# Kernel optimization log

Measured on AMD Instinct MI355X. Metric: run time of the kernel, lower is better.

Reference implementation:

```python
"""One post-norm (DeepNorm) hybrid decoder layer with two parallel causal token mixers.

The mixers are multi-head latent attention (DeepSeek-V3 style: low-rank q and kv latents plus
a decoupled rotary key) and differential attention (Diff-Transformer style). They read the same
residual-stream input and share ONE combined input projection, whose columns also hold the two
per-channel branch gates. Each branch is projected to D_MODEL, the branches are merged by sigmoid
gates, and ONE output projection follows. Then x <- LayerNorm(alpha*x + mixer(x)) and
x <- LayerNorm(alpha*x + SwiGLU(x)).

Inputs: x (BATCH, SEQ, D_MODEL) float32 and per-layer weights stacked on a leading DEPTH axis.
Output: (BATCH, SEQ, D_MODEL).
"""
import math
import jax, jax.numpy as jnp
from jax import lax
import numpy as np

D_MODEL = 2048
BATCH = 2
SEQ = 4096
DEPTH = 1

MLA_HEADS = 8
MLA_Q_RANK = 512
MLA_KV_RANK = 512
MLA_NOPE_DIM = 128
MLA_ROPE_DIM = 64
MLA_V_DIM = 128
DIFF_HEADS = 8
DIFF_QK_DIM = 64
DIFF_V_DIM = 2 * DIFF_QK_DIM
D_FF = -(-8 * D_MODEL // (3 * 256)) * 256
ROPE_THETA = 10000.0
Q_BLOCK = 128
ALPHA = (2 * DEPTH) ** 0.25
BETA = (8 * DEPTH) ** -0.25
RMS_EPS = 1e-6
SUBLN_EPS = 1e-5
LN_EPS = 1e-5

IN_SIZES = (
    MLA_Q_RANK,
    MLA_KV_RANK,
    MLA_ROPE_DIM,
    DIFF_HEADS * 2 * DIFF_QK_DIM,
    DIFF_HEADS * 2 * DIFF_QK_DIM,
    DIFF_HEADS * DIFF_V_DIM,
    D_MODEL,
    D_MODEL,
)
IN_WIDTH = sum(IN_SIZES)


def _rms_norm(x, g, eps):
    xf = x.astype(jnp.float32)
    y = xf * lax.rsqrt(jnp.mean(xf * xf, axis=-1, keepdims=True) + eps)
    return (y * g.astype(jnp.float32)).astype(x.dtype)


def _layer_norm(x, g, b):
    xf = x.astype(jnp.float32)
    mu = jnp.mean(xf, axis=-1, keepdims=True)
    xc = xf - mu
    var = jnp.mean(xc * xc, axis=-1, keepdims=True)
    y = xc * lax.rsqrt(var + LN_EPS) * g.astype(jnp.float32) + b.astype(jnp.float32)
    return y.astype(x.dtype)


def _rope_tables(seq, dim):
    inv_freq = 1.0 / (ROPE_THETA ** (jnp.arange(0, dim, 2, dtype=jnp.float32) / dim))
    ang = jnp.arange(seq, dtype=jnp.float32)[:, None] * inv_freq[None, :]
    return jnp.cos(ang), jnp.sin(ang)


def _apply_rope(x, cos, sin):
    xf = x.astype(jnp.float32)
    x1, x2 = jnp.split(xf, 2, axis=-1)
    shape = (1, cos.shape[0]) + (1,) * (x.ndim - 3) + (cos.shape[1],)
    c = cos.reshape(shape)
    s = sin.reshape(shape)
    return jnp.concatenate([x1 * c - x2 * s, x2 * c + x1 * s], axis=-1).astype(x.dtype)


def _causal_multimap_attention(q, k, v, coef, scale):
    """q, k: (B, S, H, M, Dk) with M softmax maps per head; v: (B, S, H, Dv); coef: (M,).
    out[t] = sum_{s<=t} (sum_m coef[m] * softmax_s(scale * q_m[t].k_m[s])) v[s].
    Swept over blocks of Q_BLOCK query rows with a causal mask."""
    B, S, H, M, Dk = q.shape
    Dv = v.shape[-1]
    nb = S // Q_BLOCK
    q_blocks = jnp.moveaxis(q.reshape(B, nb, Q_BLOCK, H, M, Dk), 1, 0)
    k_pos = jnp.arange(S)
    coef32 = coef.astype(jnp.float32)

    def block(args):
        qb, i = args
        s = jnp.einsum('bqhmd,bkhmd->bhmqk', qb, k,
                       preferred_element_type=jnp.float32) * scale
        q_pos = i * Q_BLOCK + jnp.arange(Q_BLOCK)
        causal = k_pos[None, :] <= q_pos[:, None]
        s = jnp.where(causal, s, -jnp.inf)
        p = jax.nn.softmax(s, axis=-1)
        w = jnp.einsum('bhmqk,m->bhqk', p, coef32)
        o = jnp.einsum('bhqk,bkhd->bqhd', w.astype(v.dtype), v,
                       preferred_element_type=jnp.float32)
        return o.astype(v.dtype)

    out = lax.map(block, (q_blocks, jnp.arange(nb)))
    return jnp.moveaxis(out, 0, 1).reshape(B, S, H, Dv)


def _mla_branch(c_q, c_kv, k_rope, q_norm_g, w_uq, kv_norm_g, w_ukv, cos, sin):
    B, S, _ = c_q.shape
    q = (_rms_norm(c_q, q_norm_g, RMS_EPS) @ w_uq).reshape(B, S, MLA_HEADS, MLA_NOPE_DIM + MLA_ROPE_DIM)
    q_nope, q_pe = jnp.split(q, [MLA_NOPE_DIM], axis=-1)
    q_pe = _apply_rope(q_pe, cos, sin)
    kv = (_rms_norm(c_kv, kv_norm_g, RMS_EPS) @ w_ukv).reshape(B, S, MLA_HEADS, MLA_NOPE_DIM + MLA_V_DIM)
    k_nope, v = jnp.split(kv, [MLA_NOPE_DIM], axis=-1)
    k_pe = _apply_rope(k_rope, cos, sin)
    k_pe = jnp.broadcast_to(k_pe[:, :, None, :], (B, S, MLA_HEADS, MLA_ROPE_DIM))
    q_full = jnp.concatenate([q_nope, q_pe], axis=-1)[:, :, :, None, :]
    k_full = jnp.concatenate([k_nope, k_pe], axis=-1)[:, :, :, None, :]
    scale = (MLA_NOPE_DIM + MLA_ROPE_DIM) ** -0.5
    out = _causal_multimap_attention(q_full, k_full, v, jnp.ones((1,), jnp.float32), scale)
    return out.reshape(B, S, MLA_HEADS * MLA_V_DIM)


def _diff_branch(dq, dk, dv, lq1, lk1, lq2, lk2, subln_g, lambda_init, cos, sin):
    B, S, _ = dq.shape
    q = _apply_rope(dq.reshape(B, S, DIFF_HEADS, 2, DIFF_QK_DIM), cos, sin)
    k = _apply_rope(dk.reshape(B, S, DIFF_HEADS, 2, DIFF_QK_DIM), cos, sin)
    v = dv.reshape(B, S, DIFF_HEADS, DIFF_V_DIM)
    lam = (jnp.exp(jnp.sum(lq1.astype(jnp.float32) * lk1.astype(jnp.float32)))
           - jnp.exp(jnp.sum(lq2.astype(jnp.float32) * lk2.astype(jnp.float32)))
           + lambda_init)
    coef = jnp.stack([jnp.ones_like(lam), -lam])
    out = _causal_multimap_attention(q, k, v, coef, DIFF_QK_DIM ** -0.5)
    out = _rms_norm(out, subln_g, SUBLN_EPS) * (1.0 - lambda_init)
    return out.reshape(B, S, DIFF_HEADS * DIFF_V_DIM)


def setup_inputs(seed: int = 0) -> dict:
    key = jax.random.key(seed)
    ks = jax.random.split(key, 20)
    f32 = jnp.float32

    def nrm(k, shape, scale):
        return jax.random.normal(k, shape, f32) * scale

    def gain(k, shape):
        return 1.0 + 0.02 * jax.random.normal(k, shape, f32)

    L = DEPTH
    mla_out = MLA_HEADS * MLA_V_DIM
    diff_out = DIFF_HEADS * DIFF_V_DIM
    return {
        'x': jax.random.normal(ks[0], (BATCH, SEQ, D_MODEL), f32),
        'w_in': nrm(ks[1], (L, D_MODEL, IN_WIDTH), D_MODEL ** -0.5),
        'mla_q_norm': gain(ks[2], (L, MLA_Q_RANK)),
        'mla_w_uq': nrm(ks[3], (L, MLA_Q_RANK, MLA_HEADS * (MLA_NOPE_DIM + MLA_ROPE_DIM)), MLA_Q_RANK ** -0.5),
        'mla_kv_norm': gain(ks[4], (L, MLA_KV_RANK)),
        'mla_w_ukv': nrm(ks[5], (L, MLA_KV_RANK, MLA_HEADS * (MLA_NOPE_DIM + MLA_V_DIM)), MLA_KV_RANK ** -0.5),
        'diff_lambda_q1': nrm(ks[6], (L, DIFF_QK_DIM), 0.1),
        'diff_lambda_k1': nrm(ks[7], (L, DIFF_QK_DIM), 0.1),
        'diff_lambda_q2': nrm(ks[8], (L, DIFF_QK_DIM), 0.1),
        'diff_lambda_k2': nrm(ks[9], (L, DIFF_QK_DIM), 0.1),
        'diff_subln': gain(ks[10], (L, DIFF_V_DIM)),
        'w_branch_a': nrm(ks[11], (L, mla_out, D_MODEL), BETA * mla_out ** -0.5),
        'w_branch_b': nrm(ks[12], (L, diff_out, D_MODEL), BETA * diff_out ** -0.5),
        'w_out': nrm(ks[13], (L, D_MODEL, D_MODEL), BETA * D_MODEL ** -0.5),
        'ln1_g': gain(ks[14], (L, D_MODEL)),
        'ln1_b': nrm(ks[15], (L, D_MODEL), 0.02),
        'w_ffn_in': nrm(ks[16], (L, D_MODEL, 2 * D_FF), D_MODEL ** -0.5),
        'w_ffn_down': nrm(ks[17], (L, D_FF, D_MODEL), BETA * D_FF ** -0.5),
        'ln2_g': gain(ks[18], (L, D_MODEL)),
        'ln2_b': nrm(ks[19], (L, D_MODEL), 0.02),
    }


def reference(x, w_in, mla_q_norm, mla_w_uq, mla_kv_norm, mla_w_ukv,
              diff_lambda_q1, diff_lambda_k1, diff_lambda_q2, diff_lambda_k2, diff_subln,
              w_branch_a, w_branch_b, w_out, ln1_g, ln1_b,
              w_ffn_in, w_ffn_down, ln2_g, ln2_b):
    S = x.shape[1]
    cos_a, sin_a = _rope_tables(S, MLA_ROPE_DIM)
    cos_b, sin_b = _rope_tables(S, DIFF_QK_DIM)
    split_at = np.cumsum(IN_SIZES)[:-1].tolist()
    h = x
    for l in range(DEPTH):
        lambda_init = 0.8 - 0.6 * math.exp(-0.3 * l)
        proj = h @ w_in[l]
        c_q, c_kv, k_rope, dq, dk, dv, g_a, g_b = jnp.split(proj, split_at, axis=-1)
        y_a = _mla_branch(c_q, c_kv, k_rope, mla_q_norm[l], mla_w_uq[l],
                          mla_kv_norm[l], mla_w_ukv[l], cos_a, sin_a) @ w_branch_a[l]
        y_b = _diff_branch(dq, dk, dv, diff_lambda_q1[l], diff_lambda_k1[l],
                           diff_lambda_q2[l], diff_lambda_k2[l], diff_subln[l],
                           lambda_init, cos_b, sin_b) @ w_branch_b[l]
        mixed = (jax.nn.sigmoid(g_a) * y_a + jax.nn.sigmoid(g_b) * y_b) @ w_out[l]
        h = _layer_norm(ALPHA * h + mixed, ln1_g[l], ln1_b[l])
        gate, up = jnp.split(h @ w_ffn_in[l], 2, axis=-1)
        ffn = (jax.nn.silu(gate) * up) @ w_ffn_down[l]
        h = _layer_norm(ALPHA * h + ffn, ln2_g[l], ln2_b[l])
    return h
```

## Files before the change

kernel.hip:

```cpp
#include <hip/hip_runtime.h>
#include <hip/hip_cooperative_groups.h>
#include <cstdio>
#include <cstdint>
#include <cmath>
namespace cg = cooperative_groups;

#define LAS __attribute__((address_space(3)))
typedef unsigned short bf16_t;
typedef short bf16x8 __attribute__((ext_vector_type(8)));
typedef float f32x4 __attribute__((ext_vector_type(4)));
typedef float f32x2 __attribute__((ext_vector_type(2)));
typedef float f32x16 __attribute__((ext_vector_type(16)));
typedef unsigned u32x4 __attribute__((ext_vector_type(4)));
typedef unsigned u32x2 __attribute__((ext_vector_type(2)));

constexpr int T = 8192, SEQ = 4096, DM = 2048, DFF = 5632, INW = 8256;
constexpr float ALPHA = 1.189207115002721f;
constexpr float LOG2E = 1.4426950408889634f;
constexpr float QS_MLA = 0.07216878364870322f * LOG2E;
constexpr float QS_DIF = 0.125f * LOG2E;
constexpr int NWAVES = 8, NTHR = 512;
constexpr int LDS_BYTES = 131072 + 64;

constexpr size_t MiB = 1u << 20;
constexpr size_t WS_ROPE = 1 * MiB;
constexpr size_t WS_SSQ = 2 * MiB, WS_SSKV = 2 * MiB + 512 * 1024;
constexpr size_t WS_WIN = 4 * MiB;
constexpr size_t WS_WDV = 33 * MiB;
constexpr size_t WS_WUQ = 37 * MiB;
constexpr size_t WS_WUK = 39 * MiB;
constexpr size_t WS_WUV = 40 * MiB;
constexpr size_t WS_WBA = 41 * MiB, WS_WBB = 45 * MiB;
constexpr size_t WS_WOUT = 49 * MiB;
constexpr size_t WS_WFI = 57 * MiB;
constexpr size_t WS_WFD = 101 * MiB;
constexpr size_t WS_XB = 124 * MiB;
constexpr size_t WS_MLAO = 124 * MiB, WS_DIFO = 140 * MiB;
constexpr size_t WS_H1B = 124 * MiB;
constexpr size_t WS_CQ = 156 * MiB, WS_CKV = 164 * MiB;
constexpr size_t WS_QD = 172 * MiB, WS_KD = 188 * MiB, WS_VDT = 204 * MiB;
constexpr size_t WS_QM = 220 * MiB, WS_KM = 244 * MiB, WS_VMT = 268 * MiB;
constexpr size_t WS_GA = 284 * MiB, WS_GB = 316 * MiB;
constexpr size_t WS_TMP = 172 * MiB;
constexpr size_t WS_MIX = 236 * MiB;
constexpr size_t WS_PRE = 284 * MiB;
constexpr size_t WS_H1 = 172 * MiB;
constexpr size_t WS_ACT = 172 * MiB;
constexpr size_t WS_END = 352 * MiB;

struct Params {
    const float* x; const float* w_in; const float* qn; const float* w_uq; const float* kvn; const float* w_ukv;
    const float* lq1; const float* lk1; const float* lq2; const float* lk2; const float* subln;
    const float* w_ba; const float* w_bb; const float* w_out; const float* ln1g; const float* ln1b;
    const float* w_fi; const float* w_fd; const float* ln2g; const float* ln2b;
    float* out; unsigned char* ws;
    float inv_freq[32];
    int ph_lo, ph_hi;
};

typedef __bf16 bf16x2_t __attribute__((ext_vector_type(2)));
__device__ __forceinline__ unsigned cvt_pk_bf16(float lo, float hi) { f32x2 v = {lo, hi}; bf16x2_t b = __builtin_convertvector(v, bf16x2_t); return __builtin_bit_cast(unsigned, b); }
__device__ __forceinline__ u32x4 pack8(f32x4 a, f32x4 b) { u32x4 w; w.x = cvt_pk_bf16(a[0], a[1]); w.y = cvt_pk_bf16(a[2], a[3]); w.z = cvt_pk_bf16(b[0], b[1]); w.w = cvt_pk_bf16(b[2], b[3]); return w; }
__device__ __forceinline__ void unpack8(u32x4 w, f32x4& a, f32x4& b) {
    a[0] = __uint_as_float(w.x << 16); a[1] = __uint_as_float(w.x & 0xffff0000u); a[2] = __uint_as_float(w.y << 16); a[3] = __uint_as_float(w.y & 0xffff0000u);
    b[0] = __uint_as_float(w.z << 16); b[1] = __uint_as_float(w.z & 0xffff0000u); b[2] = __uint_as_float(w.w << 16); b[3] = __uint_as_float(w.w & 0xffff0000u); }
__device__ __forceinline__ float sigmoidf_(float v) { return __builtin_amdgcn_rcpf(1.0f + __builtin_amdgcn_exp2f(-v * LOG2E)); }
__device__ __forceinline__ f32x4 rope4(f32x4 v, f32x4 cs) { f32x4 o; o[0] = v[0] * cs[0] - v[1] * cs[1]; o[1] = v[1] * cs[0] + v[0] * cs[1]; o[2] = v[2] * cs[2] - v[3] * cs[3]; o[3] = v[3] * cs[2] + v[2] * cs[3]; return o; }

namespace pg8 {
constexpr int BM = 256, BK = 64, HALF = 128, HTB = HALF * BK * 2, STAGE_BYTES = 8 * HTB, NXCD = 8;
__host__ __device__ __forceinline__ int lds_byte(int r, int c) { const int st = (r >> 4) * 2 + (c >> 5), rr = r & 15, cc = c & 31, ob = rr * 64 + cc * 2; return st * 1024 + (ob ^ (((ob >> 9) & 1) << 5)); }
__host__ __device__ __forceinline__ void stage_rc(int b, int& R, int& C) { const int st = b / 1024, sb = b % 1024, swz = sb ^ (((sb >> 9) & 1) << 5); R = (st >> 1) * 16 + swz / 64; C = (st & 1) * 32 + (swz % 64) / 2; }
__host__ __device__ __forceinline__ int perm32(int rho) { const int n = rho >> 4, i = rho & 15; return 8 * (i >> 2) + 4 * n + (i & 3); }

struct Unit { int pm, pn, sel; const char* a; const char* b; };

struct SegOrder {
    const bf16_t *A0, *B0, *A1, *B1, *A2, *B2; int nM0, nN0, nM1, nN1, nM2, nN2; int nwg, G, c, K;
    __device__ __forceinline__ void init(int K_, int G_, int c_) { K = K_; G = G_; c = c_; nwg = nM0 * nN0 + nM1 * nN1 + nM2 * nN2; }
    __device__ __forceinline__ bool next(int i, Unit& u) const {
        const long L = (long)i * G + c; if (L >= nwg) return false;
        int wgid = (int)L; { const int q = nwg / NXCD, r = nwg % NXCD, xcd = wgid % NXCD, off = wgid / NXCD; wgid = (xcd < r ? xcd * (q + 1) : r * (q + 1) + (xcd - r) * q) + off; }
        int nM = nM0, nN = nN0, sel = 0; uintptr_t pa = (uintptr_t)A0, pb = (uintptr_t)B0;
        if (wgid >= nM0 * nN0) { wgid -= nM0 * nN0; nM = nM1; nN = nN1; sel = 1; pa = (uintptr_t)A1; pb = (uintptr_t)B1;
            if (wgid >= nM1 * nN1) { wgid -= nM1 * nN1; nM = nM2; nN = nN2; sel = 2; pa = (uintptr_t)A2; pb = (uintptr_t)B2; } }
        const int nig = 8 * nN, gid = wgid / nig, fm = gid * 8, gsz = (nM - fm) < 8 ? (nM - fm) : 8;
        u.pm = fm + ((wgid % nig) % gsz); u.pn = (wgid % nig) / gsz; u.sel = sel;
        u.a = (const char*)(pa + (size_t)u.pm * BM * K * 2); u.b = (const char*)(pb + (size_t)u.pn * BM * K * 2); return true;
    }
    __device__ __forceinline__ const char* A(const Unit& u) const { return u.a; }
// ... 354 lines not shown
      for (int i = gt; i < SEQ * 32; i += NGT) { const int pos = i >> 5, k = i & 31; const float ang = (float)pos * p.inv_freq[k];
          double rev = (double)ang * 0.15915494309189535; rev -= floor(rev); const float rv = (float)rev;
          rt[2 * i] = __builtin_amdgcn_cosf(rv); rt[2 * i + 1] = __builtin_amdgcn_sinf(rv); } }
}

__device__ __forceinline__ float wave_sum(float v) {
#pragma unroll
    for (int o = 1; o < 64; o <<= 1) v += __shfl_xor(v, o);
    return v;
}
template <bool BF> __device__ __forceinline__ void ln_rows(const float* in, const float* g, const float* b, float* outf, bf16_t* outb, int wid, int lane) {
    const int gw = blockIdx.x * NWAVES + wid, NGW = gridDim.x * NWAVES;
    for (int row = gw; row < T; row += NGW) {
        const f32x4* xr = (const f32x4*)(in + (size_t)row * DM) + 2 * lane;
        f32x4 v[8]; float s = 0.f;
#pragma unroll
        for (int j = 0; j < 4; ++j) { v[2 * j] = xr[128 * j]; v[2 * j + 1] = xr[128 * j + 1]; }
#pragma unroll
        for (int j = 0; j < 8; ++j) s += (v[j][0] + v[j][1]) + (v[j][2] + v[j][3]);
        const float mean = wave_sum(s) * (1.f / DM); float s2 = 0.f;
#pragma unroll
        for (int j = 0; j < 8; ++j) { v[j] = v[j] - mean; s2 += (v[j][0] * v[j][0] + v[j][1] * v[j][1]) + (v[j][2] * v[j][2] + v[j][3] * v[j][3]); }
        const float rstd = 1.0f / sqrtf(wave_sum(s2) * (1.f / DM) + 1e-5f);
#pragma unroll
        for (int j = 0; j < 4; ++j) { const int c = 512 * j + 8 * lane;
            const f32x4 g0 = *(const f32x4*)(g + c), g1 = *(const f32x4*)(g + c + 4), b0 = *(const f32x4*)(b + c), b1 = *(const f32x4*)(b + c + 4);
            const f32x4 y0 = v[2 * j] * rstd * g0 + b0, y1 = v[2 * j + 1] * rstd * g1 + b1;
            if (BF) *(u32x4*)(outb + (size_t)row * DM + c) = pack8(y0, y1);
            else { *(f32x4*)(outf + (size_t)row * DM + c) = y0; *(f32x4*)(outf + (size_t)row * DM + c + 4) = y1; } }
        if (BF && lane == 0) { outf[2 * row] = mean; outf[2 * row + 1] = rstd; }
    }
}

template <int DQK>
__device__ __forceinline__ void attn_pass(const bf16_t* __restrict__ Qg, int qstride, const bf16_t* __restrict__ Kg, int kstride, const bf16_t* __restrict__ Vt,
                                          int q0, LAS unsigned char* lds, f32x16 (&o)[4], int tid_in, int wid, int lane_in) {
    int tid = tid_in; asm volatile("" : "+v"(tid)); const int lane = tid & 63; (void)lane_in;
    constexpr int KROWB = DQK * 2 + 16, VROWB = 144, KBUF = 64 * KROWB, VBUF = 128 * VROWB, STAGE = KBUF + VBUF;
    constexpr int KCH = DQK / 8, NKL = (64 * KCH) / NTHR, ND = DQK / 16;
    static_assert(2 * STAGE <= LDS_BYTES && (64 * KCH) % NTHR == 0, "attention LDS");
    const int r32 = lane & 31, hi = lane >> 5;
    const int NT = (q0 + 256) >> 6;
    bf16x8 qf[ND];
    { const bf16_t* qrow = Qg + (size_t)(q0 + 32 * wid + r32) * qstride + 8 * hi;
#pragma unroll
      for (int dd = 0; dd < ND; ++dd) qf[dd] = *(const bf16x8*)(qrow + 16 * dd); }
    u32x4 kreg[NKL], vreg[2];
    unsigned kog[NKL], kol[NKL], vog[2], vol[2];
#pragma unroll
    for (int i = 0; i < NKL; ++i) { const int ch = tid + NTHR * i, kr = ch / KCH, kc = ch % KCH; kog[i] = (unsigned)(kr * kstride + kc * 8) * 2u; kol[i] = (unsigned)(kr * KROWB + kc * 16); }
#pragma unroll
    for (int i = 0; i < 2; ++i) { const int ch = tid + NTHR * i; vog[i] = (unsigned)((ch >> 3) * 4096 + (ch & 7) * 8) * 2u; vol[i] = (unsigned)(KBUF + (ch >> 3) * VROWB + (ch & 7) * 16); }
#define ATT_LOAD(j) do { const char* kb_ = (const char*)Kg + (size_t)(64 * (j)) * kstride * 2; const char* vb_ = (const char*)Vt + (size_t)(64 * (j)) * 2; \
        _Pragma("unroll") for (int i = 0; i < NKL; ++i) kreg[i] = *(const u32x4*)(kb_ + kog[i]); \
        _Pragma("unroll") for (int i = 0; i < 2; ++i) vreg[i] = *(const u32x4*)(vb_ + vog[i]); } while (0)
#define ATT_STORE(buf) do { LAS unsigned char* base_ = lds + (buf) * STAGE; \
        _Pragma("unroll") for (int i = 0; i < NKL; ++i) *(LAS u32x4*)(base_ + kol[i]) = kreg[i]; \
        _Pragma("unroll") for (int i = 0; i < 2; ++i) *(LAS u32x4*)(base_ + vol[i]) = vreg[i]; } while (0)
    float mrun = -INFINITY, lrun = 0.f;
#pragma unroll
    for (int d0 = 0; d0 < 4; ++d0)
#pragma unroll
        for (int r = 0; r < 16; ++r) o[d0][r] = 0.f;
    const int prow = ((r32 & ~12) | ((r32 & 4) << 1) | ((r32 & 8) >> 1));
    const int koff = prow * KROWB + 16 * hi, voff = KBUF + r32 * VROWB + 16 * hi;
    const int qg = q0 + 32 * wid + r32, qmaxw = q0 + 32 * wid + 31;
    ATT_LOAD(0); ATT_STORE(0); __syncthreads();
    for (int j = 0; j < NT; ++j) {
        if (j + 1 < NT) ATT_LOAD(j + 1);
        if (64 * j <= qmaxw) {
            LAS unsigned char* base = lds + (j & 1) * STAGE;
            f32x16 s0, s1;
#pragma unroll
            for (int r = 0; r < 16; ++r) { s0[r] = 0.f; s1[r] = 0.f; }
#pragma unroll
            for (int dd = 0; dd < ND; ++dd) {
                const bf16x8 k0 = *(const LAS bf16x8*)(base + koff + 32 * dd), k1 = *(const LAS bf16x8*)(base + koff + 32 * KROWB + 32 * dd);
                s0 = __builtin_amdgcn_mfma_f32_32x32x16_bf16(k0, qf[dd], s0, 0, 0, 0);
                s1 = __builtin_amdgcn_mfma_f32_32x32x16_bf16(k1, qf[dd], s1, 0, 0, 0);
            }
            __builtin_amdgcn_sched_group_barrier(0x100, 2, 0);
#pragma unroll
            for (int dd = 0; dd < ND - 1; ++dd) { __builtin_amdgcn_sched_group_barrier(0x100, 2, 0); __builtin_amdgcn_sched_group_barrier(0x008, 2, 0); }
            __builtin_amdgcn_sched_group_barrier(0x008, 2, 0);
            __builtin_amdgcn_sched_barrier(0);
            if (j >= NT - 4) { const int kb = 64 * j + 8 * hi;
#pragma unroll
                for (int r = 0; r < 16; ++r) { const int kv = kb + 16 * (r >> 3) + (r & 7); if (kv > qg) s0[r] = -INFINITY; if (kv + 32 > qg) s1[r] = -INFINITY; } }
            float mx = fmaxf(s0[0], s1[0]);
#pragma unroll
            for (int r = 1; r < 16; ++r) mx = fmaxf(mx, fmaxf(s0[r], s1[r]));
            mx = fmaxf(mx, __shfl_xor(mx, 32));
            if (__any(mx > mrun + 8.0f)) {
                const float mnew = fmaxf(mrun, mx), al = __builtin_amdgcn_exp2f(mrun - mnew); mrun = mnew; lrun *= al;
#pragma unroll
                for (int d0 = 0; d0 < 4; ++d0)
#pragma unroll
                    for (int r = 0; r < 16; ++r) o[d0][r] *= al;
            }
            float ps = 0.f;
#pragma unroll
            for (int r = 0; r < 16; ++r) { s0[r] = __builtin_amdgcn_exp2f(s0[r] - mrun); s1[r] = __builtin_amdgcn_exp2f(s1[r] - mrun); ps += s0[r] + s1[r]; }
            lrun += ps;
            bf16x8 pk[4];
            { u32x4 w;
              w.x = cvt_pk_bf16(s0[0], s0[1]); w.y = cvt_pk_bf16(s0[2], s0[3]); w.z = cvt_pk_bf16(s0[4], s0[5]); w.w = cvt_pk_bf16(s0[6], s0[7]); pk[0] = __builtin_bit_cast(bf16x8, w);
              w.x = cvt_pk_bf16(s0[8], s0[9]); w.y = cvt_pk_bf16(s0[10], s0[11]); w.z = cvt_pk_bf16(s0[12], s0[13]); w.w = cvt_pk_bf16(s0[14], s0[15]); pk[1] = __builtin_bit_cast(bf16x8, w);
              w.x = cvt_pk_bf16(s1[0], s1[1]); w.y = cvt_pk_bf16(s1[2], s1[3]); w.z = cvt_pk_bf16(s1[4], s1[5]); w.w = cvt_pk_bf16(s1[6], s1[7]); pk[2] = __builtin_bit_cast(bf16x8, w);
              w.x = cvt_pk_bf16(s1[8], s1[9]); w.y = cvt_pk_bf16(s1[10], s1[11]); w.z = cvt_pk_bf16(s1[12], s1[13]); w.w = cvt_pk_bf16(s1[14], s1[15]); pk[3] = __builtin_bit_cast(bf16x8, w); }
#pragma unroll
            for (int sp = 0; sp < 4; ++sp)
#pragma unroll
                for (int d0 = 0; d0 < 4; ++d0) {
                    const bf16x8 vf = *(const LAS bf16x8*)(base + voff + d0 * 32 * VROWB + 32 * sp);
                    o[d0] = __builtin_amdgcn_mfma_f32_32x32x16_bf16(vf, pk[sp], o[d0], 0, 0, 0);
                }
            __builtin_amdgcn_sched_group_barrier(0x100, 2, 0);
#pragma unroll
            for (int i = 0; i < 14; ++i) { __builtin_amdgcn_sched_group_barrier(0x008, 1, 0); __builtin_amdgcn_sched_group_barrier(0x100, 1, 0); }
            __builtin_amdgcn_sched_group_barrier(0x008, 2, 0);
            __builtin_amdgcn_sched_barrier(0);
        }
        if (j + 1 < NT) ATT_STORE((j + 1) & 1);
        __syncthreads();
    }
    lrun += __shfl_xor(lrun, 32);
    const float rl = 1.0f / lrun;
#pragma unroll
    for (int d0 = 0; d0 < 4; ++d0)
#pragma unroll
        for (int r = 0; r < 16; ++r) o[d0][r] *= rl;
#undef ATT_LOAD
#undef ATT_STORE
}
__device__ __forceinline__ void attn_store(const f32x16 (&o)[4], bf16_t* orow, int hi) {
#pragma unroll
    for (int d0 = 0; d0 < 4; ++d0)
#pragma unroll
        for (int g = 0; g < 4; ++g) { u32x2 w; w.x = cvt_pk_bf16(o[d0][4 * g], o[d0][4 * g + 1]); w.y = cvt_pk_bf16(o[d0][4 * g + 2], o[d0][4 * g + 3]);
            *(u32x2*)(orow + 32 * d0 + 8 * g + 4 * hi) = w; }
}
__device__ __forceinline__ void attention_phase(const Params& p, LAS unsigned char* lds, int tid, int wid, int lane) {
    const bf16_t* QM = (const bf16_t*)(p.ws + WS_QM); const bf16_t* KM = (const bf16_t*)(p.ws + WS_KM); const bf16_t* VMT = (const bf16_t*)(p.ws + WS_VMT);
    const bf16_t* QD = (const bf16_t*)(p.ws + WS_QD); const bf16_t* KD = (const bf16_t*)(p.ws + WS_KD); const bf16_t* VDT = (const bf16_t*)(p.ws + WS_VDT);
    bf16_t* MLAO = (bf16_t*)(p.ws + WS_MLAO); bf16_t* DIFO = (bf16_t*)(p.ws + WS_DIFO);
    const int r32 = lane & 31, hi = lane >> 5;
    for (int u = blockIdx.x; u < 256; u += gridDim.x) {
        const int bh = u >> 4, b = bh >> 3, h = bh & 7, qbm = u & 15, qbd = 15 - qbm;
        f32x16 o[4];
#ifndef ATTMASK
#define ATTMASK 3
#endif
        if (ATTMASK & 1) {
            const int q0 = qbm * 256;
            attn_pass<192>(QM + (size_t)b * SEQ * 1536 + h * 192, 1536, KM + (size_t)b * SEQ * 1536 + h * 192, 1536, VMT + (size_t)(b * 1024 + h * 128) * 4096, q0, lds, o, tid, wid, lane);
            attn_store(o, MLAO + (size_t)(b * SEQ + q0 + 32 * wid + r32) * 1024 + h * 128, hi);
        }
        if (ATTMASK & 2) {
            const int q0 = qbd * 256; unsigned o1p[4][8];
            attn_pass<64>(QD + (size_t)b * SEQ * 1024 + h * 128, 1024, KD + (size_t)b * SEQ * 1024 + h * 128, 1024, VDT + (size_t)(b * 1024 + h * 128) * 4096, q0, lds, o, tid, wid, lane);
#pragma unroll
            for (int d0 = 0; d0 < 4; ++d0)
#pragma unroll
                for (int r = 0; r < 8; ++r) o1p[d0][r] = cvt_pk_bf16(o[d0][2 * r], o[d0][2 * r + 1]);
            attn_pass<64>(QD + (size_t)b * SEQ * 1024 + h * 128 + 64, 1024, KD + (size_t)b * SEQ * 1024 + h * 128 + 64, 1024, VDT + (size_t)(b * 1024 + h * 128) * 4096, q0, lds, o, tid, wid, lane);
            const float lam = expf(wave_sum(p.lq1[lane] * p.lk1[lane])) - expf(wave_sum(p.lq2[lane] * p.lk2[lane])) + 0.2f;
            float ss = 0.f;
#pragma unroll
            for (int d0 = 0; d0 < 4; ++d0)
#pragma unroll
                for (int r = 0; r < 16; ++r) { const unsigned w = o1p[d0][r >> 1]; const float a1 = (r & 1) ? __uint_as_float(w & 0xffff0000u) : __uint_as_float(w << 16); const float v = a1 - lam * o[d0][r]; o[d0][r] = v; ss += v * v; }
            ss += __shfl_xor(ss, 32);
            const float rs = __builtin_amdgcn_rsqf(ss * (1.0f / 128.0f) + 1e-5f) * 0.8f;
#pragma unroll
            for (int d0 = 0; d0 < 4; ++d0)
#pragma unroll
                for (int g = 0; g < 4; ++g) { const f32x4 gv = *(const f32x4*)(p.subln + 32 * d0 + 8 * g + 4 * hi);
#pragma unroll
                    for (int e = 0; e < 4; ++e) o[d0][4 * g + e] *= rs * gv[e]; }
            attn_store(o, DIFO + (size_t)(b * SEQ + q0 + 32 * wid + r32) * 1024 + h * 128, hi);
        }
    }
}


__device__ __forceinline__ float bf2f(bf16_t v) { return __uint_as_float(((unsigned)v) << 16); }
#ifndef STOPAT
#define STOPAT 99
#endif
#define DUMP_BEGIN() const size_t NTOT_ = (size_t)T * DM; for (size_t i_ = (size_t)blockIdx.x * NTHR + threadIdx.x; i_ < NTOT_; i_ += (size_t)gridDim.x * NTHR) { float acc_ = 0.f;
#define DUMP_BF(off, n) acc_ += bf2f(((const bf16_t*)(ws + (off)))[i_ % (size_t)(n)]);
#define DUMP_F32(off, n) acc_ += ((const float*)(ws + (off)))[i_ % (size_t)(n)];
#define DUMP_END() p.out[i_] = acc_; } return;

__device__ __forceinline__ void krope_phase(const Params& p, LAS unsigned char* lds, int tid, int wid, int lane) {
    const bf16_t* XB = (const bf16_t*)(p.ws + WS_XB); const bf16_t* WK = (const bf16_t*)(p.ws + WS_WIN) + (size_t)7168 * 2048;
    bf16_t* KM = (bf16_t*)(p.ws + WS_KM); const float* ROPE = (const float*)(p.ws + WS_ROPE);
    const int r32 = lane & 31, hi = lane >> 5;
    LAS float* red = (LAS float*)lds;
    for (int blk = blockIdx.x; blk < T / 32; blk += gridDim.x) {
        const bf16_t* ap = XB + (size_t)(blk * 32 + r32) * 2048 + wid * 256 + 8 * hi;
        const bf16_t* bp = WK + (size_t)r32 * 2048 + wid * 256 + 8 * hi;
        f32x16 c0, c1;
#pragma unroll
        for (int r = 0; r < 16; ++r) { c0[r] = 0.f; c1[r] = 0.f; }
#pragma unroll 4
        for (int dd = 0; dd < 16; ++dd) {
            const bf16x8 a = *(const bf16x8*)(ap + 16 * dd), b0 = *(const bf16x8*)(bp + 16 * dd), b1 = *(const bf16x8*)(bp + (size_t)32 * 2048 + 16 * dd);
            c0 = __builtin_amdgcn_mfma_f32_32x32x16_bf16(a, b0, c0, 0, 0, 0);
            c1 = __builtin_amdgcn_mfma_f32_32x32x16_bf16(a, b1, c1, 0, 0, 0);
        }
#pragma unroll
        for (int r = 0; r < 16; ++r) { const int row = (r & 3) + 8 * (r >> 2) + 4 * hi;
// ... 142 lines not shown
              for (int it = me * NWAVES + wid; it < 88 * 64; it += nidle * NWAVES) transpose_item(p.w_fd, DM, nullptr, p.ws, 7, scr, it, lane); } }
    }
    if (IN(7) && IN(8)) GRID_SYNC();
    if IN(8) {
        pg8::SegOrder S; S.A0 = (const bf16_t*)(ws + WS_ACT); S.B0 = (const bf16_t*)(ws + WS_WFD); S.nM0 = 32; S.nN0 = 8;
        S.A1 = S.B1 = S.A2 = S.B2 = nullptr; S.nM1 = S.nN1 = S.nM2 = S.nN2 = 0; S.init(DFF, G, c);
        EpiResLn E{(float*)(ws + WS_PRE), (const float*)(ws + WS_SSQ), p.ln1g, p.ln1b};
        pg8::gemm_phase(lds, S, E);
    }
    if (IN(8) && IN(9)) GRID_SYNC();
    if IN(9) ln_rows<false>((const float*)(ws + WS_PRE), p.ln2g, p.ln2b, p.out, nullptr, wid, lane);
}

extern "C" void kernel_launch(void* const* d_in, const int* in_sizes, int n_in, void* d_out, int out_size, void* d_ws, size_t ws_size, hipStream_t stream) {
    static int grid_blocks = 0;
    if (grid_blocks == 0) {
        if (n_in != 20 || in_sizes[0] != T * DM || out_size != T * DM || ws_size < WS_END) { fprintf(stderr, "kernel_launch: unexpected shapes (n_in %d, in0 %d, out %d, ws %zu)\n", n_in, n_in > 0 ? in_sizes[0] : -1, out_size, ws_size); grid_blocks = -1; return; }
        int dev = 0, cus = 0, per_cu = 0;
        (void)hipGetDevice(&dev);
        (void)hipDeviceGetAttribute(&cus, hipDeviceAttributeMultiprocessorCount, dev);
        if (hipFuncSetAttribute((const void*)fwd_megakernel, hipFuncAttributeMaxDynamicSharedMemorySize, LDS_BYTES) != hipSuccess) { fprintf(stderr, "kernel_launch: hipFuncSetAttribute failed\n"); grid_blocks = -1; return; }
        if (hipOccupancyMaxActiveBlocksPerMultiprocessor(&per_cu, (const void*)fwd_megakernel, NTHR, LDS_BYTES) != hipSuccess || per_cu < 1) { fprintf(stderr, "kernel_launch: occupancy query failed (%d)\n", per_cu); (void)hipGetLastError(); per_cu = 1; }
        grid_blocks = cus * (per_cu > 1 ? 1 : per_cu);
        if (grid_blocks > 256) grid_blocks = 256;
    }
    if (grid_blocks < 0) return;
    Params p{};
    p.x = (const float*)d_in[0]; p.w_in = (const float*)d_in[1]; p.qn = (const float*)d_in[2]; p.w_uq = (const float*)d_in[3]; p.kvn = (const float*)d_in[4]; p.w_ukv = (const float*)d_in[5];
    p.lq1 = (const float*)d_in[6]; p.lk1 = (const float*)d_in[7]; p.lq2 = (const float*)d_in[8]; p.lk2 = (const float*)d_in[9]; p.subln = (const float*)d_in[10];
    p.w_ba = (const float*)d_in[11]; p.w_bb = (const float*)d_in[12]; p.w_out = (const float*)d_in[13]; p.ln1g = (const float*)d_in[14]; p.ln1b = (const float*)d_in[15];
    p.w_fi = (const float*)d_in[16]; p.w_fd = (const float*)d_in[17]; p.ln2g = (const float*)d_in[18]; p.ln2b = (const float*)d_in[19];
    p.out = (float*)d_out; p.ws = (unsigned char*)d_ws;
    for (int i = 0; i < 32; ++i) p.inv_freq[i] = 1.0f / powf(10000.0f, (float)(2 * i) / 64.0f);
    if (hipMemsetAsync(d_ws, 0, 16384, stream) != hipSuccess) { fprintf(stderr, "kernel_launch: memset failed\n"); return; }
#ifndef MK_LAUNCHES
#define MK_LAUNCHES 1
#endif
    for (int li = 0; li < MK_LAUNCHES; ++li) {
        p.ph_lo = (MK_LAUNCHES == 1) ? 0 : li; p.ph_hi = (MK_LAUNCHES == 1) ? 10 : li + 1;
        void* args[] = {&p};
        hipError_t e = hipLaunchCooperativeKernel((const void*)fwd_megakernel, dim3(grid_blocks), dim3(NTHR), args, LDS_BYTES, stream);
        if (e != hipSuccess) { fprintf(stderr, "cooperative launch failed: %s (grid %d)\n", hipGetErrorString(e), grid_blocks); break; }
    }
}
```

Baseline: 1.365 ms.

## Rework attention with direct-to-LDS loads, software-pipelined LDS reads, and LPT work scheduling

The attention inner loop now uses global_load_lds DMA into swizzled LDS buffers instead of staging through registers. It also issues ds_read_b128 ahead of the MFMAs with explicit lgkmcnt waits, to overlap LDS latency with matrix math. Differential attention's two sub-maps now run concurrently on separate wave groups over 128-row query blocks and are combined through LDS. A host-computed longest-processing-time schedule balances the MLA and diff work units across blocks and XCDs. This adds inline-asm wait counting and an extra LDS exchange with barriers, which increases complexity and raises the risk of subtle race or ordering bugs.

```diff
diff --git a/kernel.hip b/kernel.hip
--- a/kernel.hip
+++ b/kernel.hip
@@ -56,6 +56,7 @@
     float* out; unsigned char* ws;
     float inv_freq[32];
     int ph_lo, ph_hi;
+    unsigned char sched[128];
 };
 
 typedef __bf16 bf16x2_t __attribute__((ext_vector_type(2)));
@@ -476,97 +477,94 @@
     }
 }
 
-template <int DQK>
-__device__ __forceinline__ void attn_pass(const bf16_t* __restrict__ Qg, int qstride, const bf16_t* __restrict__ Kg, int kstride, const bf16_t* __restrict__ Vt,
-                                          int q0, LAS unsigned char* lds, f32x16 (&o)[4], int tid_in, int wid, int lane_in) {
-    int tid = tid_in; asm volatile("" : "+v"(tid)); const int lane = tid & 63; (void)lane_in;
-    constexpr int KROWB = DQK * 2 + 16, VROWB = 144, KBUF = 64 * KROWB, VBUF = 128 * VROWB, STAGE = KBUF + VBUF;
-    constexpr int KCH = DQK / 8, NKL = (64 * KCH) / NTHR, ND = DQK / 16;
-    static_assert(2 * STAGE <= LDS_BYTES && (64 * KCH) % NTHR == 0, "attention LDS");
-    const int r32 = lane & 31, hi = lane >> 5;
-    const int NT = (q0 + 256) >> 6;
+template <int KROW> __device__ __forceinline__ int kswz(int row, int cc) { return KROW == 192 ? ((cc & ~7) | ((cc ^ (row >> 1)) & 7)) : (cc ^ (row & 15)); }
+
+#ifndef QKA
+#define QKA 2
+#endif
+#ifndef PVA
+#define PVA 3
+#endif
+template <int KROW, int ND>
+__device__ __forceinline__ void attn_core(const bf16_t* __restrict__ Qw  , const bf16_t* __restrict__ Kg, int kstride, const bf16_t* __restrict__ Vt,
+                                          int qmin  , int NT, int kcol0, LAS unsigned char* lds, f32x16 (&o)[4], int tid_in) {
+    constexpr int KCH = KROW / 8, KBYTES = 64 * KROW * 2, VBYTES = 128 * 128, STAGE = KBYTES + VBYTES, NKI = KBYTES / 1024 / NWAVES;
+    static_assert(2 * STAGE <= 131072 && KBYTES % (1024 * NWAVES) == 0, "attention LDS");
+    int tid = tid_in; asm volatile("" : "+v"(tid));
+    const int lane = tid & 63, wid = __builtin_amdgcn_readfirstlane(tid >> 6), r32 = lane & 31, hi = lane >> 5;
     bf16x8 qf[ND];
-    { const bf16_t* qrow = Qg + (size_t)(q0 + 32 * wid + r32) * qstride + 8 * hi;
-#pragma unroll
-      for (int dd = 0; dd < ND; ++dd) qf[dd] = *(const bf16x8*)(qrow + 16 * dd); }
-    u32x4 kreg[NKL], vreg[2];
-    unsigned kog[NKL], kol[NKL], vog[2], vol[2];
-#pragma unroll
-    for (int i = 0; i < NKL; ++i) { const int ch = tid + NTHR * i, kr = ch / KCH, kc = ch % KCH; kog[i] = (unsigned)(kr * kstride + kc * 8) * 2u; kol[i] = (unsigned)(kr * KROWB + kc * 16); }
-#pragma unroll
-    for (int i = 0; i < 2; ++i) { const int ch = tid + NTHR * i; vog[i] = (unsigned)((ch >> 3) * 4096 + (ch & 7) * 8) * 2u; vol[i] = (unsigned)(KBUF + (ch >> 3) * VROWB + (ch & 7) * 16); }
-#define ATT_LOAD(j) do { const char* kb_ = (const char*)Kg + (size_t)(64 * (j)) * kstride * 2; const char* vb_ = (const char*)Vt + (size_t)(64 * (j)) * 2; \
-        _Pragma("unroll") for (int i = 0; i < NKL; ++i) kreg[i] = *(const u32x4*)(kb_ + kog[i]); \
-        _Pragma("unroll") for (int i = 0; i < 2; ++i) vreg[i] = *(const u32x4*)(vb_ + vog[i]); } while (0)
-#define ATT_STORE(buf) do { LAS unsigned char* base_ = lds + (buf) * STAGE; \
-        _Pragma("unroll") for (int i = 0; i < NKL; ++i) *(LAS u32x4*)(base_ + kol[i]) = kreg[i]; \
-        _Pragma("unroll") for (int i = 0; i < 2; ++i) *(LAS u32x4*)(base_ + vol[i]) = vreg[i]; } while (0)
+#pragma unroll
+    for (int dd = 0; dd < ND; ++dd) qf[dd] = *(const bf16x8*)(Qw + 16 * dd);
+    unsigned kog[NKI], vog[2];
+#pragma unroll
+    for (int i = 0; i < NKI; ++i) { const int q = (wid * NKI + i) * 64 + lane, row = q / KCH, ccp = q % KCH; kog[i] = (unsigned)(row * kstride + kswz<KROW>(row, ccp) * 8) * 2u; }
+#pragma unroll
+    for (int i = 0; i < 2; ++i) { const int q = (wid * 2 + i) * 64 + lane, d = q >> 3, ccp = q & 7; vog[i] = (unsigned)(d * 4096 + (ccp ^ ((d >> 1) & 7)) * 8) * 2u; }
+#define ATT_DMA(j, buf) do { const char* kb_ = (const char*)Kg + (size_t)(64 * (j)) * kstride * 2; const char* vb_ = (const char*)Vt + (size_t)(64 * (j)) * 2; \
+        _Pragma("unroll") for (int i = 0; i < NKI; ++i) __builtin_amdgcn_global_load_lds((const unsigned*)(kb_ + kog[i]), (LAS unsigned*)(lds + (buf) * STAGE + (wid * NKI + i) * 1024), 16, 0, 0); \
+        _Pragma("unroll") for (int i = 0; i < 2; ++i) __builtin_amdgcn_global_load_lds((const unsigned*)(vb_ + vog[i]), (LAS unsigned*)(lds + (buf) * STAGE + KBYTES + (wid * 2 + i) * 1024), 16, 0, 0); } while (0)
+    const int prow = ((r32 & ~12) | ((r32 & 4) << 1) | ((r32 & 8) >> 1));
+    int koffs[4], voffs[4]; const unsigned lds0 = (unsigned)(uintptr_t)lds;
+#pragma unroll
+    for (int m = 0; m < 4; ++m) {
+        koffs[m] = (int)lds0 + prow * KROW * 2 + 16 * (KROW == 192 ? (kcol0 + ((2 * m + hi) ^ ((prow >> 1) & 7))) : ((kcol0 ^ (prow & 8)) + ((2 * m + hi) ^ (prow & 7))));
+        voffs[m] = (int)lds0 + KBYTES + r32 * 128 + 16 * ((2 * m + hi) ^ ((r32 >> 1) & 7)); }
     float mrun = -INFINITY, lrun = 0.f;
 #pragma unroll
     for (int d0 = 0; d0 < 4; ++d0)
 #pragma unroll
         for (int r = 0; r < 16; ++r) o[d0][r] = 0.f;
-    const int prow = ((r32 & ~12) | ((r32 & 4) << 1) | ((r32 & 8) >> 1));
-    const int koff = prow * KROWB + 16 * hi, voff = KBUF + r32 * VROWB + 16 * hi;
-    const int qg = q0 + 32 * wid + r32, qmaxw = q0 + 32 * wid + 31;
-    ATT_LOAD(0); ATT_STORE(0); __syncthreads();
-    for (int j = 0; j < NT; ++j) {
-        if (j + 1 < NT) ATT_LOAD(j + 1);
-        if (64 * j <= qmaxw) {
-            LAS unsigned char* base = lds + (j & 1) * STAGE;
-            f32x16 s0, s1;
-#pragma unroll
-            for (int r = 0; r < 16; ++r) { s0[r] = 0.f; s1[r] = 0.f; }
-#pragma unroll
-            for (int dd = 0; dd < ND; ++dd) {
-                const bf16x8 k0 = *(const LAS bf16x8*)(base + koff + 32 * dd), k1 = *(const LAS bf16x8*)(base + koff + 32 * KROWB + 32 * dd);
-                s0 = __builtin_amdgcn_mfma_f32_32x32x16_bf16(k0, qf[dd], s0, 0, 0, 0);
-                s1 = __builtin_amdgcn_mfma_f32_32x32x16_bf16(k1, qf[dd], s1, 0, 0, 0);
-            }
-            __builtin_amdgcn_sched_group_barrier(0x100, 2, 0);
-#pragma unroll
-            for (int dd = 0; dd < ND - 1; ++dd) { __builtin_amdgcn_sched_group_barrier(0x100, 2, 0); __builtin_amdgcn_sched_group_barrier(0x008, 2, 0); }
-            __builtin_amdgcn_sched_group_barrier(0x008, 2, 0);
-            __builtin_amdgcn_sched_barrier(0);
-            if (j >= NT - 4) { const int kb = 64 * j + 8 * hi;
-#pragma unroll
-                for (int r = 0; r < 16; ++r) { const int kv = kb + 16 * (r >> 3) + (r & 7); if (kv > qg) s0[r] = -INFINITY; if (kv + 32 > qg) s1[r] = -INFINITY; } }
-            float mx = fmaxf(s0[0], s1[0]);
-#pragma unroll
-            for (int r = 1; r < 16; ++r) mx = fmaxf(mx, fmaxf(s0[r], s1[r]));
-            mx = fmaxf(mx, __shfl_xor(mx, 32));
-            if (__any(mx > mrun + 8.0f)) {
-                const float mnew = fmaxf(mrun, mx), al = __builtin_amdgcn_exp2f(mrun - mnew); mrun = mnew; lrun *= al;
-#pragma unroll
-                for (int d0 = 0; d0 < 4; ++d0)
-#pragma unroll
-                    for (int r = 0; r < 16; ++r) o[d0][r] *= al;
-            }
-            float ps = 0.f;
-#pragma unroll
-            for (int r = 0; r < 16; ++r) { s0[r] = __builtin_amdgcn_exp2f(s0[r] - mrun); s1[r] = __builtin_amdgcn_exp2f(s1[r] - mrun); ps += s0[r] + s1[r]; }
-            lrun += ps;
-            bf16x8 pk[4];
-            { u32x4 w;
-              w.x = cvt_pk_bf16(s0[0], s0[1]); w.y = cvt_pk_bf16(s0[2], s0[3]); w.z = cvt_pk_bf16(s0[4], s0[5]); w.w = cvt_pk_bf16(s0[6], s0[7]); pk[0] = __builtin_bit_cast(bf16x8, w);
-              w.x = cvt_pk_bf16(s0[8], s0[9]); w.y = cvt_pk_bf16(s0[10], s0[11]); w.z = cvt_pk_bf16(s0[12], s0[13]); w.w = cvt_pk_bf16(s0[14], s0[15]); pk[1] = __builtin_bit_cast(bf16x8, w);
-              w.x = cvt_pk_bf16(s1[0], s1[1]); w.y = cvt_pk_bf16(s1[2], s1[3]); w.z = cvt_pk_bf16(s1[4], s1[5]); w.w = cvt_pk_bf16(s1[6], s1[7]); pk[2] = __builtin_bit_cast(bf16x8, w);
-              w.x = cvt_pk_bf16(s1[8], s1[9]); w.y = cvt_pk_bf16(s1[10], s1[11]); w.z = cvt_pk_bf16(s1[12], s1[13]); w.w = cvt_pk_bf16(s1[14], s1[15]); pk[3] = __builtin_bit_cast(bf16x8, w); }
-#pragma unroll
-            for (int sp = 0; sp < 4; ++sp)
-#pragma unroll
-                for (int d0 = 0; d0 < 4; ++d0) {
-                    const bf16x8 vf = *(const LAS bf16x8*)(base + voff + d0 * 32 * VROWB + 32 * sp);
-                    o[d0] = __builtin_amdgcn_mfma_f32_32x32x16_bf16(vf, pk[sp], o[d0], 0, 0, 0);
-                }
-            __builtin_amdgcn_sched_group_barrier(0x100, 2, 0);
-#pragma unroll
-            for (int i = 0; i < 14; ++i) { __builtin_amdgcn_sched_group_barrier(0x008, 1, 0); __builtin_amdgcn_sched_group_barrier(0x100, 1, 0); }
-            __builtin_amdgcn_sched_group_barrier(0x008, 2, 0);
-            __builtin_amdgcn_sched_barrier(0);
-        }
-        if (j + 1 < NT) ATT_STORE((j + 1) & 1);
-        __syncthreads();
+    const int qg = qmin + r32, qmaxw = qmin + 31;
+#define DSR(dst, addr, off) asm volatile("ds_read_b128 %0, %1 offset:%2" : "=&v"(dst) : "v"(addr), "n"(off))
+#define LGK2(K, x, y) asm volatile("s_waitcnt lgkmcnt(%2)" : "+v"(x), "+v"(y) : "n"(K))
+#define LGK1(K, x) asm volatile("s_waitcnt lgkmcnt(%1)" : "+v"(x) : "n"(K))
+#define QKLOAD(dd, buf) do { DSR(ka[dd], koffs[(dd) & 3], (buf) * STAGE + 128 * ((dd) >> 2)); DSR(kb[dd], koffs[(dd) & 3], (buf) * STAGE + 128 * ((dd) >> 2) + 32 * KROW * 2); } while (0)
+#define QKSTEP(dd, buf) do { if ((dd) + 2 < ND) QKLOAD(((dd) + 2 < ND ? (dd) + 2 : 0), buf); \
+        LGK2(((dd) + 2 < ND ? 4 : ((dd) + 1 < ND ? 2 : 0)), ka[dd], kb[dd]); \
+        s0 = __builtin_amdgcn_mfma_f32_32x32x16_bf16(ka[dd], qf[dd], s0, 0, 0, 0); s1 = __builtin_amdgcn_mfma_f32_32x32x16_bf16(kb[dd], qf[dd], s1, 0, 0, 0); } while (0)
+#define PVLOAD(i, buf) DSR(vf[i], voffs[(i) >> 2], (buf) * STAGE + ((i) & 3) * 4096)
+#define PVSTEP(i, buf) do { if ((i) + 4 < 16) PVLOAD(((i) + 4 < 16 ? (i) + 4 : 0), buf); \
+        LGK1((15 - (i) < 4 ? 15 - (i) : 4), vf[i]); \
+        o[(i) & 3] = __builtin_amdgcn_mfma_f32_32x32x16_bf16(vf[i], pk[(i) >> 2], o[(i) & 3], 0, 0, 0); } while (0)
+#define ATT_COMPUTE(j, buf) do { if (64 * (j) <= qmaxw) { \
+        f32x16 s0, s1; \
+        _Pragma("unroll") for (int r = 0; r < 16; ++r) { s0[r] = 0.f; s1[r] = 0.f; } \
+        { bf16x8 ka[ND], kb[ND]; \
+          QKLOAD(0, buf); QKLOAD(1, buf); \
+          QKSTEP(0, buf); QKSTEP(1, buf); QKSTEP(2, buf); QKSTEP(3, buf); \
+          if constexpr (ND == 12) { QKSTEP((ND == 12 ? 4 : 0), buf); QKSTEP((ND == 12 ? 5 : 0), buf); QKSTEP((ND == 12 ? 6 : 0), buf); QKSTEP((ND == 12 ? 7 : 0), buf); \
+                                    QKSTEP((ND == 12 ? 8 : 0), buf); QKSTEP((ND == 12 ? 9 : 0), buf); QKSTEP((ND == 12 ? 10 : 0), buf); QKSTEP((ND == 12 ? 11 : 0), buf); } } \
+        if (64 * (j) + 63 > qmin) { const int kb_ = 64 * (j) + 8 * hi; \
+            _Pragma("unroll") for (int r = 0; r < 16; ++r) { const int kv = kb_ + 16 * (r >> 3) + (r & 7); if (kv > qg) s0[r] = -INFINITY; if (kv + 32 > qg) s1[r] = -INFINITY; } } \
+        float mx = fmaxf(s0[0], s1[0]); \
+        _Pragma("unroll") for (int r = 1; r < 16; ++r) mx = fmaxf(mx, fmaxf(s0[r], s1[r])); \
+        mx = fmaxf(mx, __shfl_xor(mx, 32)); \
+        if (__any(mx > mrun + 8.0f)) { \
+            const float mnew = fmaxf(mrun, mx), al = __builtin_amdgcn_exp2f(mrun - mnew); mrun = mnew; lrun *= al; \
+            _Pragma("unroll") for (int d0 = 0; d0 < 4; ++d0) _Pragma("unroll") for (int r = 0; r < 16; ++r) o[d0][r] *= al; } \
+        bf16x8 vf[16]; \
+        PVLOAD(0, buf); PVLOAD(1, buf); PVLOAD(2, buf); PVLOAD(3, buf); \
+        float ps = 0.f; \
+        _Pragma("unroll") for (int r = 0; r < 16; ++r) { s0[r] = __builtin_amdgcn_exp2f(s0[r] - mrun); s1[r] = __builtin_amdgcn_exp2f(s1[r] - mrun); ps += s0[r] + s1[r]; } \
+        lrun += ps; \
+        bf16x8 pk[4]; \
+        { u32x4 w; \
+          w.x = cvt_pk_bf16(s0[0], s0[1]); w.y = cvt_pk_bf16(s0[2], s0[3]); w.z = cvt_pk_bf16(s0[4], s0[5]); w.w = cvt_pk_bf16(s0[6], s0[7]); pk[0] = __builtin_bit_cast(bf16x8, w); \
+          w.x = cvt_pk_bf16(s0[8], s0[9]); w.y = cvt_pk_bf16(s0[10], s0[11]); w.z = cvt_pk_bf16(s0[12], s0[13]); w.w = cvt_pk_bf16(s0[14], s0[15]); pk[1] = __builtin_bit_cast(bf16x8, w); \
+          w.x = cvt_pk_bf16(s1[0], s1[1]); w.y = cvt_pk_bf16(s1[2], s1[3]); w.z = cvt_pk_bf16(s1[4], s1[5]); w.w = cvt_pk_bf16(s1[6], s1[7]); pk[2] = __builtin_bit_cast(bf16x8, w); \
+          w.x = cvt_pk_bf16(s1[8], s1[9]); w.y = cvt_pk_bf16(s1[10], s1[11]); w.z = cvt_pk_bf16(s1[12], s1[13]); w.w = cvt_pk_bf16(s1[14], s1[15]); pk[3] = __builtin_bit_cast(bf16x8, w); } \
+        PVSTEP(0, buf); PVSTEP(1, buf); PVSTEP(2, buf); PVSTEP(3, buf); PVSTEP(4, buf); PVSTEP(5, buf); PVSTEP(6, buf); PVSTEP(7, buf); \
+        PVSTEP(8, buf); PVSTEP(9, buf); PVSTEP(10, buf); PVSTEP(11, buf); PVSTEP(12, buf); PVSTEP(13, buf); PVSTEP(14, buf); PVSTEP(15, buf); \
+    } } while (0)
+#define ATT_WAITBAR() do { asm volatile("s_waitcnt vmcnt(0) lgkmcnt(0)" ::: "memory"); __builtin_amdgcn_s_barrier(); asm volatile("" ::: "memory"); } while (0)
+    ATT_DMA(0, 0); ATT_WAITBAR();
+    for (int j = 0; j < NT; j += 2) {
+        ATT_DMA(j + 1, 1);
+        ATT_COMPUTE(j, 0);
+        ATT_WAITBAR();
+        if (j + 2 < NT) ATT_DMA(j + 2, 0);
+        ATT_COMPUTE(j + 1, 1);
+        ATT_WAITBAR();
     }
     lrun += __shfl_xor(lrun, 32);
     const float rl = 1.0f / lrun;
@@ -574,8 +572,16 @@
     for (int d0 = 0; d0 < 4; ++d0)
 #pragma unroll
         for (int r = 0; r < 16; ++r) o[d0][r] *= rl;
-#undef ATT_LOAD
-#undef ATT_STORE
+#undef ATT_DMA
+#undef ATT_COMPUTE
+#undef DSR
+#undef LGK1
+#undef LGK2
+#undef QKLOAD
+#undef QKSTEP
+#undef PVLOAD
+#undef PVSTEP
+#undef ATT_WAITBAR
 }
 __device__ __forceinline__ void attn_store(const f32x16 (&o)[4], bf16_t* orow, int hi) {
 #pragma unroll
@@ -584,45 +590,58 @@
         for (int g = 0; g < 4; ++g) { u32x2 w; w.x = cvt_pk_bf16(o[d0][4 * g], o[d0][4 * g + 1]); w.y = cvt_pk_bf16(o[d0][4 * g + 2], o[d0][4 * g + 3]);
             *(u32x2*)(orow + 32 * d0 + 8 * g + 4 * hi) = w; }
 }
-__device__ __forceinline__ void attention_phase(const Params& p, LAS unsigned char* lds, int tid, int wid, int lane) {
+__device__ __forceinline__ void attention_phase(const Params& p, LAS unsigned char* lds, int tid, int wid, int lane_unused) {
     const bf16_t* QM = (const bf16_t*)(p.ws + WS_QM); const bf16_t* KM = (const bf16_t*)(p.ws + WS_KM); const bf16_t* VMT = (const bf16_t*)(p.ws + WS_VMT);
     const bf16_t* QD = (const bf16_t*)(p.ws + WS_QD); const bf16_t* KD = (const bf16_t*)(p.ws + WS_KD); const bf16_t* VDT = (const bf16_t*)(p.ws + WS_VDT);
     bf16_t* MLAO = (bf16_t*)(p.ws + WS_MLAO); bf16_t* DIFO = (bf16_t*)(p.ws + WS_DIFO);
-    const int r32 = lane & 31, hi = lane >> 5;
-    for (int u = blockIdx.x; u < 256; u += gridDim.x) {
-        const int bh = u >> 4, b = bh >> 3, h = bh & 7, qbm = u & 15, qbd = 15 - qbm;
-        f32x16 o[4];
-#ifndef ATTMASK
-#define ATTMASK 3
-#endif
-        if (ATTMASK & 1) {
-            const int q0 = qbm * 256;
-            attn_pass<192>(QM + (size_t)b * SEQ * 1536 + h * 192, 1536, KM + (size_t)b * SEQ * 1536 + h * 192, 1536, VMT + (size_t)(b * 1024 + h * 128) * 4096, q0, lds, o, tid, wid, lane);
-            attn_store(o, MLAO + (size_t)(b * SEQ + q0 + 32 * wid + r32) * 1024 + h * 128, hi);
-        }
-        if (ATTMASK & 2) {
-            const int q0 = qbd * 256; unsigned o1p[4][8];
-            attn_pass<64>(QD + (size_t)b * SEQ * 1024 + h * 128, 1024, KD + (size_t)b * SEQ * 1024 + h * 128, 1024, VDT + (size_t)(b * 1024 + h * 128) * 4096, q0, lds, o, tid, wid, lane);
-#pragma unroll
-            for (int d0 = 0; d0 < 4; ++d0)
-#pragma unroll
-                for (int r = 0; r < 8; ++r) o1p[d0][r] = cvt_pk_bf16(o[d0][2 * r], o[d0][2 * r + 1]);
-            attn_pass<64>(QD + (size_t)b * SEQ * 1024 + h * 128 + 64, 1024, KD + (size_t)b * SEQ * 1024 + h * 128 + 64, 1024, VDT + (size_t)(b * 1024 + h * 128) * 4096, q0, lds, o, tid, wid, lane);
-            const float lam = expf(wave_sum(p.lq1[lane] * p.lk1[lane])) - expf(wave_sum(p.lq2[lane] * p.lk2[lane])) + 0.2f;
-            float ss = 0.f;
-#pragma unroll
-            for (int d0 = 0; d0 < 4; ++d0)
-#pragma unroll
-                for (int r = 0; r < 16; ++r) { const unsigned w = o1p[d0][r >> 1]; const float a1 = (r & 1) ? __uint_as_float(w & 0xffff0000u) : __uint_as_float(w << 16); const float v = a1 - lam * o[d0][r]; o[d0][r] = v; ss += v * v; }
-            ss += __shfl_xor(ss, 32);
-            const float rs = __builtin_amdgcn_rsqf(ss * (1.0f / 128.0f) + 1e-5f) * 0.8f;
-#pragma unroll
-            for (int d0 = 0; d0 < 4; ++d0)
-#pragma unroll
-                for (int g = 0; g < 4; ++g) { const f32x4 gv = *(const f32x4*)(p.subln + 32 * d0 + 8 * g + 4 * hi);
-#pragma unroll
-                    for (int e = 0; e < 4; ++e) o[d0][4 * g + e] *= rs * gv[e]; }
-            attn_store(o, DIFO + (size_t)(b * SEQ + q0 + 32 * wid + r32) * 1024 + h * 128, hi);
+    const int G = gridDim.x;
+#define LANE_FRESH() int t_ = tid; asm volatile("" : "+v"(t_)); const int r32 = t_ & 31, hi = (t_ >> 5) & 1
+    for (int blk = blockIdx.x; blk < 256; blk += G) {
+        const int v = (G % 8 == 0) ? (blk % 8) * 32 + blk / 8 : blk;
+        const int bh = v >> 4, b = bh >> 3, h = bh & 7, slot0 = (v & 15) * 8;
+        for (int si = 0; si < 8; ++si) {
+            const int code = p.sched[slot0 + si];
+            if (code == 255) break;
+            f32x16 o[4];
+            if (code < 32) {
+                const int q0 = code * 256, qmin = q0 + 32 * wid;
+                { LANE_FRESH();
+                attn_core<192, 12>(QM + (size_t)(b * SEQ + qmin + r32) * 1536 + h * 192 + 8 * hi, KM + (size_t)b * SEQ * 1536 + h * 192, 1536,
+                                   VMT + (size_t)(b * 1024 + h * 128) * 4096, qmin, (q0 + 256) >> 6, 0, lds, o, tid); }
+                { LANE_FRESH(); attn_store(o, MLAO + (size_t)(b * SEQ + qmin + r32) * 1024 + h * 128, hi); }
+            } else {
+                const int q0 = (code - 32) * 128, map = wid >> 2, qmin = q0 + 32 * (wid & 3);
+                { LANE_FRESH();
+                attn_core<128, 4>(QD + (size_t)(b * SEQ + qmin + r32) * 1024 + h * 128 + map * 64 + 8 * hi, KD + (size_t)b * SEQ * 1024 + h * 128, 1024,
+                                  VDT + (size_t)(b * 1024 + h * 128) * 4096, qmin, (q0 + 128) >> 6, 8 * map, lds, o, tid); }
+                LANE_FRESH(); const int lane = t_ & 63;
+                LAS float* xch = (LAS float*)lds + (size_t)(wid & 3) * 4096 + lane;
+                if (map == 1) {
+#pragma unroll
+                    for (int d0 = 0; d0 < 4; ++d0)
+#pragma unroll
+                        for (int r = 0; r < 16; ++r) xch[(d0 * 16 + r) * 64] = o[d0][r];
+                }
+                __syncthreads();
+                if (map == 0) {
+                    const float lam = expf(wave_sum(p.lq1[lane] * p.lk1[lane])) - expf(wave_sum(p.lq2[lane] * p.lk2[lane])) + 0.2f;
+                    float ss = 0.f;
+#pragma unroll
+                    for (int d0 = 0; d0 < 4; ++d0)
+#pragma unroll
+                        for (int r = 0; r < 16; ++r) { const float vv = o[d0][r] - lam * xch[(d0 * 16 + r) * 64]; o[d0][r] = vv; ss += vv * vv; }
+                    ss += __shfl_xor(ss, 32);
+                    const float rs = __builtin_amdgcn_rsqf(ss * (1.0f / 128.0f) + 1e-5f) * 0.8f;
+#pragma unroll
+                    for (int d0 = 0; d0 < 4; ++d0)
+#pragma unroll
+                        for (int g = 0; g < 4; ++g) { const f32x4 gv = *(const f32x4*)(p.subln + 32 * d0 + 8 * g + 4 * hi);
+#pragma unroll
+                            for (int e = 0; e < 4; ++e) o[d0][4 * g + e] *= rs * gv[e]; }
+                    attn_store(o, DIFO + (size_t)(b * SEQ + qmin + r32) * 1024 + h * 128, hi);
+                }
+                __syncthreads();
+            }
         }
     }
 }
@@ -831,6 +850,16 @@
     p.w_fi = (const float*)d_in[16]; p.w_fd = (const float*)d_in[17]; p.ln2g = (const float*)d_in[18]; p.ln2b = (const float*)d_in[19];
     p.out = (float*)d_out; p.ws = (unsigned char*)d_ws;
     for (int i = 0; i < 32; ++i) p.inv_freq[i] = 1.0f / powf(10000.0f, (float)(2 * i) / 64.0f);
+    {
+        int code[48], cost[48], n = 0;
+        for (int qb = 0; qb < 16; ++qb) { code[n] = qb; cost[n] = 6 * (qb + 1); ++n; }
+        for (int qh = 0; qh < 32; ++qh) { code[n] = 32 + qh; cost[n] = 2 * (qh + 1); ++n; }
+        for (int i = 0; i < n; ++i) for (int j = i + 1; j < n; ++j) if (cost[j] > cost[i]) { int t = cost[i]; cost[i] = cost[j]; cost[j] = t; t = code[i]; code[i] = code[j]; code[j] = t; }
+        int load[16] = {0}, cnt[16] = {0};
+        for (int i = 0; i < 128; ++i) p.sched[i] = 255;
+        for (int i = 0; i < n; ++i) { int best = -1; for (int w = 0; w < 16; ++w) if (cnt[w] < 8 && (best < 0 || load[w] < load[best])) best = w;
+            p.sched[best * 8 + cnt[best]++] = (unsigned char)code[i]; load[best] += cost[i]; }
+    }
     if (hipMemsetAsync(d_ws, 0, 16384, stream) != hipSuccess) { fprintf(stderr, "kernel_launch: memset failed\n"); return; }
 #ifndef MK_LAUNCHES
 #define MK_LAUNCHES 1
```

After: 1.290 ms. 5.5% less time.
